# Optimization experiments

Measured on AMD Instinct MI355X. Metric: run time of the kernel, lower is better.

The kernel has to match this reference:

```python
"""Hybrid decoder block over all SEQ positions at once.

16 learned meta tokens (Hymba style) are prepended to the sequence. Each layer is one
pre-norm mixer sub-layer. A single combined input projection feeds two parallel causal
branches, each widened Mamba-style with a SiLU gate path:
  A) a multi-scale causal pooling mixer (PoolFormer style): trailing means over 2/4/8/16
     positions per channel group, minus the token, per-group linear map, per-channel scale;
  B) a chunked gated DeltaNet (Qwen3-Next style): short causal conv on q/k/v, L2-normalised
     q/k, per-head decay and beta, gated RMSNorm on the output.
Each branch is projected to D_MODEL, the branches are merged with per-channel sigmoid gates
(Griffin style), then one output projection and a residual add. A final RMSNorm follows and
the meta-token positions are dropped.

Inputs: x (BATCH, SEQ, D_MODEL) float32 plus learned parameters (stacked over DEPTH).
Output: (BATCH, SEQ, D_MODEL).
"""
import jax
import jax.numpy as jnp
from jax import lax
import numpy as np

D_MODEL = 2048
BATCH = 4
SEQ = 2048
DEPTH = 1

N_META = 16
POOL_GROUPS = 4
POOL_WINDOWS = (2, 4, 8, 16)
POOL_WIDTH = D_MODEL // 2
POOL_GROUP_DIM = POOL_WIDTH // POOL_GROUPS
DN_HEADS = 16
DN_HEAD_DIM = 128
DN_WIDTH = DN_HEADS * DN_HEAD_DIM
CONV_WIDTH = 4
CHUNK = 64
NORM_EPS = 1e-6
IN_SPLIT_SIZES = (POOL_WIDTH, POOL_WIDTH, DN_WIDTH, DN_WIDTH, DN_WIDTH, DN_WIDTH, DN_HEADS, DN_HEADS, D_MODEL, D_MODEL)
IN_COLS = 2 * POOL_WIDTH + 4 * DN_WIDTH + 2 * DN_HEADS + 2 * D_MODEL


def rmsnorm(x, w):
    xf = x.astype(jnp.float32)
    y = xf * lax.rsqrt(jnp.mean(xf * xf, axis=-1, keepdims=True) + NORM_EPS)
    return (y * w.astype(jnp.float32)).astype(x.dtype)


def l2norm(x):
    return x * lax.rsqrt(jnp.sum(x * x, axis=-1, keepdims=True) + NORM_EPS)


def causal_multiscale_pool(u, mix_w, scale):
    Bsz, L, _ = u.shape
    uf = u.astype(jnp.float32)
    csum = jnp.concatenate([jnp.zeros((Bsz, 1, POOL_WIDTH), jnp.float32), jnp.cumsum(uf, axis=1)], axis=1)
    t = jnp.arange(1, L + 1)
    pooled = []
    for gi, w in enumerate(POOL_WINDOWS):
        c = csum[..., gi * POOL_GROUP_DIM:(gi + 1) * POOL_GROUP_DIM]
        lag = jnp.pad(c, ((0, 0), (w, 0), (0, 0)))[:, :L + 1]
        cnt = jnp.minimum(t, w).astype(jnp.float32)[None, :, None]
        pooled.append((c[:, 1:] - lag[:, 1:]) / cnt)
    pooled = jnp.concatenate(pooled, axis=-1) - uf
    pooled = pooled.reshape(Bsz, L, POOL_GROUPS, POOL_GROUP_DIM)
    mixed = jnp.einsum('blgc,gcd->blgd', pooled, mix_w.astype(jnp.float32)).reshape(Bsz, L, POOL_WIDTH)
    return mixed * scale.astype(jnp.float32)


def causal_depthwise_conv_silu(x, w):
    K = w.shape[0]
    L = x.shape[1]
    xp = jnp.pad(x, ((0, 0), (K - 1, 0), (0, 0)))
    y = xp[:, K - 1:K - 1 + L] * w[K - 1]
    for kk in range(K - 1):
        y = y + xp[:, kk:kk + L] * w[kk]
    return jax.nn.silu(y)


def chunk_gated_delta_rule(q, k, v, beta, g):
    Bsz, Lp, H, Dk = q.shape
    Dv = v.shape[-1]
    N = Lp // CHUNK

    def to_chunks(t):
        return jnp.moveaxis(t.reshape((Bsz, N, CHUNK) + t.shape[2:]), 3, 1)

    q, k, v, beta, g = to_chunks(q), to_chunks(k), to_chunks(v), to_chunks(beta), to_chunks(g)
    gcum = jnp.cumsum(g, axis=-1)
    causal = jnp.tril(jnp.ones((CHUNK, CHUNK), bool))
    strict = jnp.tril(jnp.ones((CHUNK, CHUNK), bool), -1)
    diff = gcum[..., :, None] - gcum[..., None, :]
    decay = jnp.where(causal, jnp.exp(jnp.where(causal, diff, 0.0)), 0.0)
    k_beta = k * beta[..., None]
    v_beta = v * beta[..., None]
    lmat = jnp.where(strict, jnp.einsum('bhncd,bhnsd->bhncs', k_beta, k) * decay, 0.0)
    eye = jnp.eye(CHUNK, dtype=jnp.float32)
    tmat = lax.linalg.triangular_solve(eye + lmat, jnp.broadcast_to(eye, lmat.shape), left_side=True, lower=True)
    u_c = jnp.einsum('bhncs,bhnsd->bhncd', tmat, v_beta)
    w_c = jnp.einsum('bhncs,bhnsd->bhncd', tmat, k_beta * jnp.exp(gcum)[..., None])
    qk = jnp.where(causal, jnp.einsum('bhncd,bhnsd->bhncs', q, k) * decay, 0.0)
    q_dec = q * jnp.exp(gcum)[..., None]
    k_dec = k * jnp.exp(gcum[..., -1:] - gcum)[..., None]
    g_last = jnp.exp(gcum[..., -1])

    def step(S, xs):
        u_i, w_i, q_i, k_i, qk_i, gl_i = xs
        v_new = u_i - jnp.einsum('bhcd,bhde->bhce', w_i, S)
        o_i = jnp.einsum('bhcd,bhde->bhce', q_i, S) + jnp.einsum('bhcs,bhse->bhce', qk_i, v_new)
        S = S * gl_i[..., None, None] + jnp.einsum('bhcd,bhce->bhde', k_i, v_new)
        return S, o_i

    xs = tuple(jnp.moveaxis(t, 2, 0) for t in (u_c, w_c, q_dec, k_dec, qk, g_last))
    S0 = jnp.zeros((Bsz, H, Dk, Dv), jnp.float32)
    _, o = lax.scan(step, S0, xs)
    o = jnp.transpose(o, (1, 0, 3, 2, 4))
    return o.reshape(Bsz, Lp, H, Dv)


def gated_deltanet_branch(q, k, v, z, b, a, conv_w, A_log, dt_bias, norm_w):
    Bsz, L, _ = q.shape
    qkv = causal_depthwise_conv_silu(jnp.concatenate([q, k, v], axis=-1), conv_w)
    q, k, v = jnp.split(qkv.astype(jnp.float32), 3, axis=-1)
    heads = lambda t: t.reshape(Bsz, L, DN_HEADS, DN_HEAD_DIM)
    q = l2norm(heads(q)) * (DN_HEAD_DIM ** -0.5)
    k = l2norm(heads(k))
    v = heads(v)
    beta = jax.nn.sigmoid(b.astype(jnp.float32))
    g = -jnp.exp(A_log.astype(jnp.float32)) * jax.nn.softplus(a.astype(jnp.float32) + dt_bias.astype(jnp.float32))
    pad = (-N_META) % CHUNK
    front = lambda t: jnp.pad(t, ((0, 0), (pad, 0)) + ((0, 0),) * (t.ndim - 2))
    o = chunk_gated_delta_rule(front(q), front(k), front(v), front(beta), front(g))[:, pad:]
    o = rmsnorm(o, norm_w) * jax.nn.silu(heads(z.astype(jnp.float32)))
    return o.reshape(Bsz, L, DN_WIDTH)


def hybrid_layer(h, norm_w, w_in, conv_w, A_log, dt_bias, pool_mix, pool_scale, dn_norm_w, w_pool_out, w_dn_out, w_o):
    xn = rmsnorm(h, norm_w)
    proj = xn @ w_in
    splits = np.cumsum(IN_SPLIT_SIZES[:-1]).tolist()
    u_pool, z_pool, q, k, v, z_dn, b, a, gate_pool, gate_dn = jnp.split(proj, splits, axis=-1)
    y_pool = (causal_multiscale_pool(u_pool, pool_mix, pool_scale) * jax.nn.silu(z_pool.astype(jnp.float32))).astype(h.dtype)
    y_dn = gated_deltanet_branch(q, k, v, z_dn, b, a, conv_w, A_log, dt_bias, dn_norm_w).astype(h.dtype)
    merged = jax.nn.sigmoid(gate_pool) * (y_pool @ w_pool_out) + jax.nn.sigmoid(gate_dn) * (y_dn @ w_dn_out)
    return h + merged @ w_o


def setup_inputs(seed: int = 0) -> dict:
    key = jax.random.key(seed)
    ks = jax.random.split(key, 14)
    nrm = jax.random.normal
    x = nrm(ks[0], (BATCH, SEQ, D_MODEL), jnp.float32)
    meta_tokens = nrm(ks[1], (N_META, D_MODEL), jnp.float32)
    norm_w = 1.0 + 0.02 * nrm(ks[2], (DEPTH, D_MODEL), jnp.float32)
    w_in = nrm(ks[3], (DEPTH, D_MODEL, IN_COLS), jnp.float32) * D_MODEL ** -0.5
    conv_w = nrm(ks[4], (DEPTH, CONV_WIDTH, 3 * DN_WIDTH), jnp.float32) * CONV_WIDTH ** -0.5
    A_log = jnp.log(jax.random.uniform(ks[5], (DEPTH, DN_HEADS), jnp.float32, minval=1.0, maxval=16.0))
    dt = jnp.exp(jax.random.uniform(ks[6], (DEPTH, DN_HEADS), jnp.float32, minval=float(np.log(1e-3)), maxval=float(np.log(1e-1))))
    dt_bias = dt + jnp.log(-jnp.expm1(-dt))
    pool_mix = nrm(ks[7], (DEPTH, POOL_GROUPS, POOL_GROUP_DIM, POOL_GROUP_DIM), jnp.float32) * POOL_GROUP_DIM ** -0.5
    pool_scale = 1.0 + 0.02 * nrm(ks[8], (DEPTH, POOL_WIDTH), jnp.float32)
    dn_norm_w = 1.0 + 0.02 * nrm(ks[9], (DEPTH, DN_HEAD_DIM), jnp.float32)
    w_pool_out = nrm(ks[10], (DEPTH, POOL_WIDTH, D_MODEL), jnp.float32) * POOL_WIDTH ** -0.5
    w_dn_out = nrm(ks[11], (DEPTH, DN_WIDTH, D_MODEL), jnp.float32) * DN_WIDTH ** -0.5
    w_o = nrm(ks[12], (DEPTH, D_MODEL, D_MODEL), jnp.float32) * D_MODEL ** -0.5
    final_norm_w = 1.0 + 0.02 * nrm(ks[13], (D_MODEL,), jnp.float32)
    return {"x": x, "meta_tokens": meta_tokens, "norm_w": norm_w, "w_in": w_in, "conv_w": conv_w,
            "A_log": A_log, "dt_bias": dt_bias, "pool_mix": pool_mix, "pool_scale": pool_scale,
            "dn_norm_w": dn_norm_w, "w_pool_out": w_pool_out, "w_dn_out": w_dn_out, "w_o": w_o,
            "final_norm_w": final_norm_w}


def reference(x, meta_tokens, norm_w, w_in, conv_w, A_log, dt_bias, pool_mix, pool_scale, dn_norm_w, w_pool_out, w_dn_out, w_o, final_norm_w):
    Bsz = x.shape[0]
    meta = jnp.broadcast_to(meta_tokens.astype(x.dtype)[None], (Bsz, N_META, D_MODEL))
    h = jnp.concatenate([meta, x], axis=1)
    for i in range(DEPTH):
        h = hybrid_layer(h, norm_w[i], w_in[i], conv_w[i], A_log[i], dt_bias[i], pool_mix[i], pool_scale[i],
                         dn_norm_w[i], w_pool_out[i], w_dn_out[i], w_o[i])
    return rmsnorm(h[:, N_META:], final_norm_w)
```

## Files before the change

kernel.hip:

```cpp
#define MIX 0
#include <hip/hip_runtime.h>
#include <cstdint>
#include <cstdio>

typedef unsigned short bf16_t;
__device__ __forceinline__ float bf2f(bf16_t v) { return __uint_as_float(((unsigned)v) << 16); }
__device__ __forceinline__ bf16_t f2bf(float f) { unsigned u = __float_as_uint(f); return (bf16_t)((u + 0x7fffu + ((u >> 16) & 1u)) >> 16); }
__device__ __forceinline__ float sigmoidf_(float x) { return 1.f / (1.f + __expf(-x)); }
__device__ __forceinline__ float siluf_(float x) { return x / (1.f + __expf(-x)); }
__device__ __forceinline__ float softplusf_(float x) { return x > 20.f ? x : log1pf(__expf(x)); }

constexpr int DM = 2048, NB = 4, SEQ = 2048, NMETA = 16, LEXT = SEQ + NMETA;
constexpr int PW = 1024, PGD = 256, NH = 16, HD = 128, DNW = 2048, CHUNK = 64, NCH = 33, PADF = 48;
constexpr int INC = 14368;
constexpr int C_U = 0, C_ZP = 1024, C_Q = 2048, C_ZD = 8192, C_B = 10240, C_GP = 10272;
constexpr int MTOK = NB * SEQ;
constexpr int MROWS = MTOK + NMETA;
constexpr int MPAD = 8448;
constexpr int NPAD1 = 14592;
constexpr int YLD = 3072;
constexpr float EPS = 1e-6f;
constexpr int NUNITS = NB * NH * NCH;

constexpr size_t MiB = 1u << 20;
// ... 516 lines not shown
            else XB_SPIN(xb_ld(&bar[XB_TOPGEN]) == tg, bar);
            __builtin_amdgcn_fence(__ATOMIC_ACQUIRE, "agent");
            xb_add(&bar[XB_XGEN(b.x)], 1u);
            asm volatile("s_waitcnt vmcnt(0)" ::: "memory");
        } else {
            XB_SPIN(xb_ld(&bar[XB_XGEN(b.x)]) == gen, bar);
            __builtin_amdgcn_fence(__ATOMIC_ACQUIRE, "agent");
            asm volatile("s_waitcnt vmcnt(0)" ::: "memory");
        }
    }
    __syncthreads();
}

struct Args { const float* in[14]; float* out; unsigned char* ws; int ph_lo, ph_hi; };

struct Frame {
    LAS unsigned char* lds; int tid, lane, wave, vcu, G;
};

__device__ __forceinline__ void p0_transpose_item(const float* __restrict__ W, int N, int k0, int n0, bf16_t* __restrict__ WT, int ldt, int dn0, int koff, LAS float* scr, int lane) {
#pragma unroll 8
    for (int i = 0; i < 32; ++i) { const int kk = 2 * i + (lane >> 5); scr[kk * 33 + (lane & 31)] = W[(size_t)(k0 + kk) * N + n0 + (lane & 31)]; }
    LDS_WAIT(); asm volatile("" ::: "memory");
    const int c = lane & 7;
#pragma unroll
    for (int j = 0; j < 4; ++j) { const int n = (lane >> 3) + 8 * j; const LAS float* s = scr + (8 * c) * 33 + n;
        v4u o; o.x = pk2(s[0 * 33], s[1 * 33]); o.y = pk2(s[2 * 33], s[3 * 33]); o.z = pk2(s[4 * 33], s[5 * 33]); o.w = pk2(s[6 * 33], s[7 * 33]);
        *(v4u*)(WT + (size_t)(dn0 + n) * ldt + koff + k0 + 8 * c) = o; }
    LDS_WAIT(); asm volatile("" ::: "memory");
}
__device__ __forceinline__ void p0_prologue(Frame& F, const Args& a) {
    unsigned char* ws = a.ws;
    bf16_t *WinT = (bf16_t*)(ws + WS_WINT), *W2T = (bf16_t*)(ws + WS_W2T), *WoT = (bf16_t*)(ws + WS_WOT), *MixT = (bf16_t*)(ws + WS_MIXT), *XN = (bf16_t*)(ws + WS_XN);
    LAS float* scr = (LAS float*)(F.lds + RING_OFF + F.wave * 16384);
    const int gw = F.vcu * NWAVES + F.wave, NGW = F.G * NWAVES;
    constexpr int I_IN = (DM / 64) * (INC / 32), I_PO = (PW / 64) * (DM / 32), I_DN = (DNW / 64) * (DM / 32), I_WO = (DM / 64) * (DM / 32), I_MX = 4 * (PGD / 64) * (PGD / 32);
    constexpr int NITEMS = I_IN + I_PO + I_DN + I_WO + I_MX;
    for (int it = gw; it < NITEMS; it += NGW) {
        int r = it;
        if (r < I_IN) { const int nblk = INC / 32, kb = r / nblk, nb = r % nblk, n0 = 32 * nb;
            const int dn0 = n0 < C_B ? n0 : (n0 < C_GP ? 14336 + (n0 - C_B) : n0 - 32);
            p0_transpose_item(a.in[3], INC, 64 * kb, n0, WinT, DM, dn0, 0, scr, F.lane); continue; } r -= I_IN;
        if (r < I_PO) { const int nblk = DM / 32, kb = r / nblk, nb = r % nblk; p0_transpose_item(a.in[10], DM, 64 * kb, 32 * nb, W2T, YLD, 32 * nb, 0, scr, F.lane); continue; } r -= I_PO;
        if (r < I_DN) { const int nblk = DM / 32, kb = r / nblk, nb = r % nblk; p0_transpose_item(a.in[11], DM, 64 * kb, 32 * nb, W2T, YLD, 32 * nb, 1024, scr, F.lane); continue; } r -= I_DN;
        if (r < I_WO) { const int nblk = DM / 32, kb = r / nblk, nb = r % nblk; p0_transpose_item(a.in[12], DM, 64 * kb, 32 * nb, WoT, DM, 32 * nb, 0, scr, F.lane); continue; } r -= I_WO;
        { const int g = r / 32, rr = r % 32, kb = rr / 8, nb = rr % 8;
          p0_transpose_item(a.in[7] + (size_t)g * PGD * PGD, PGD, 64 * kb, 32 * nb, MixT + (size_t)g * PGD * PGD, PGD, 32 * nb, 0, scr, F.lane); }
    }
    const float* nw = a.in[2];
    for (int r = gw; r < MPAD + (NPAD1 - INC); r += NGW) {
        if (r >= MROWS) { bf16_t* o = r < MPAD ? XN + (size_t)r * DM : WinT + (size_t)(INC + (r - MPAD)) * DM;
#pragma unroll
            for (int j = 0; j < 4; ++j) *(v4u*)(o + 8 * F.lane + 512 * j) = (v4u){0u, 0u, 0u, 0u};
            continue; }
        const float* src = r < MTOK ? a.in[0] + (size_t)r * DM : a.in[1] + (size_t)(r - MTOK) * DM;
        f32x4 v[8]; float s = 0.f;
#pragma unroll
        for (int j = 0; j < 8; ++j) { v[j] = *(const f32x4*)(src + 4 * F.lane + 256 * j); s += (v[j].x * v[j].x + v[j].y * v[j].y) + (v[j].z * v[j].z + v[j].w * v[j].w); }
        const float rs = rsqrtf(wave_sum(s) * (1.f / DM) + EPS);
        unsigned long long* o8 = (unsigned long long*)(XN + (size_t)r * DM) + F.lane;
#pragma unroll
        for (int j = 0; j < 8; ++j) { const f32x4 w = *(const f32x4*)(nw + 4 * F.lane + 256 * j);
            o8[64 * j] = (unsigned long long)pk2(v[j].x * rs * w.x, v[j].y * rs * w.y) | ((unsigned long long)pk2(v[j].z * rs * w.z, v[j].w * rs * w.w) << 32); }
    }
}

template <int WIN>
__device__ __forceinline__ void p2_pool_item(const bf16_t* __restrict__ U, bf16_t* __restrict__ PO, int g, int rb, int c) {
    const int b = rb >> 8, t0 = (rb & 255) * 8, col = g * 256 + c * 8;
    pg8::u32x4 raw[WIN + 7];
#pragma unroll
    for (int j = 0; j < WIN + 7; ++j) { const int t = t0 - (WIN - 1) + j; const int row = t >= 0 ? b * SEQ + t : MTOK + NMETA + t; raw[j] = *(const pg8::u32x4*)(U + (size_t)row * 1024 + col); }
    f32x4 s0 = (f32x4){0.f, 0.f, 0.f, 0.f}, s1 = s0;
#pragma unroll
    for (int j = 0; j < WIN - 1; ++j) { f32x4 x0, x1; pg8::unpack8(raw[j], x0, x1); s0 += x0; s1 += x1; }
    constexpr float inv = 1.f / (float)WIN;
#pragma unroll
    for (int i = 0; i < 8; ++i) { f32x4 x0, x1; pg8::unpack8(raw[WIN - 1 + i], x0, x1); s0 += x0; s1 += x1;
        *(pg8::u32x4*)(PO + (size_t)(b * SEQ + t0 + i) * 1024 + col) = pg8::pack8(s0 * inv - x0, s1 * inv - x1);
        f32x4 y0, y1; pg8::unpack8(raw[i], y0, y1); s0 -= y0; s1 -= y1; }
}
__device__ __forceinline__ void p2_pool(Frame& F, const Args& a) {
    const bf16_t* U = (const bf16_t*)(a.ws + WS_U); bf16_t* PO = (bf16_t*)(a.ws + WS_POOLED);
    const int gw = F.vcu * NWAVES + F.wave, NGW = F.G * NWAVES;
    for (int wi = gw; wi < 4 * 512; wi += NGW) {
        const int g = wi >> 9, rb = (wi & 511) * 2 + (F.lane >> 5), c = F.lane & 31;
        if (g == 0) p2_pool_item<2>(U, PO, 0, rb, c); else if (g == 1) p2_pool_item<4>(U, PO, 1, rb, c); else if (g == 2) p2_pool_item<8>(U, PO, 2, rb, c); else p2_pool_item<16>(U, PO, 3, rb, c);
    }
}
__device__ __forceinline__ void p2_chunk_prep_simple(Frame& F, const Args& a) {
    const bf16_t* QKV = (const bf16_t*)(a.ws + WS_QKV); const float* BA = (const float*)(a.ws + WS_BA);
    const float *conv_w = a.in[4], *A_log = a.in[5], *dt_bias = a.in[6];
    bf16_t *NW = (bf16_t*)(a.ws + WS_CH_NW), *UU = (bf16_t*)(a.ws + WS_CH_U), *QD = (bf16_t*)(a.ws + WS_CH_QD), *KDT = (bf16_t*)(a.ws + WS_CH_KDT), *QK = (bf16_t*)(a.ws + WS_CH_QK);
    float* GL = (float*)(a.ws + WS_CH_GL);
    LAS float* sm = (LAS float*)(F.lds + RING_OFF);
    LAS float *q = sm, *k = q + 8192, *v = k + 8192, *Am = v + 8192, *Tm = Am + 4096;
    LAS float *beta = (LAS float*)(F.lds + XTRA_OFF), *gc = beta + 64;
    const int tid = F.tid, lane = F.lane, wv = F.wave;
    for (int cu = F.vcu; cu < NUNITS; cu += F.G) {
        const int n = cu % NCH, bh = cu / NCH, h = bh % NH, b = bh / NH, p0 = CHUNK * n - PADF;
        for (int idx = tid; idx < 64 * 384; idx += 512) {
            const int i = idx / 384, c3 = idx % 384, which = c3 >> 7, d = c3 & 127, col = which * 2048 + h * HD + d, p = p0 + i;
            float val = 0.f;
            if (p >= 0) { float s = 0.f;
                for (int kk = 0; kk < 4; ++kk) { const int pp = p - 3 + kk; if (pp >= 0) s += conv_w[kk * 6144 + col] * bf2f(QKV[(size_t)ext_row(b, pp) * 6144 + col]); }
                val = siluf_(s); }
            (which == 0 ? q : which == 1 ? k : v)[i * 128 + d] = val;
        }
        if (tid < 64) { const int p = p0 + tid; float be = 0.f, g = 0.f;
            if (p >= 0) { const int r = ext_row(b, p); be = sigmoidf_(BA[(size_t)r * 32 + h]); g = -__expf(A_log[h]) * softplusf_(BA[(size_t)r * 32 + 16 + h] + dt_bias[h]); }
            beta[tid] = be; gc[tid] = g; }
        __syncthreads();
        if (tid == 0) { float s = 0.f; for (int i = 0; i < 64; ++i) { s += gc[i]; gc[i] = s; } }
        for (int r = wv; r < 128; r += 8) {
            LAS float* row = (r < 64 ? q + r * 128 : k + (r - 64) * 128);
            const float a0 = row[lane], a1 = row[lane + 64];
            const float rs = rsqrtf(wave_sum(a0 * a0 + a1 * a1) + EPS) * (r < 64 ? 0.08838834764831845f : 1.f);
            row[lane] = a0 * rs; row[lane + 64] = a1 * rs;
        }
        __syncthreads();
        bf16_t* oQK = QK + (size_t)cu * 4096;
        for (int idx = tid; idx < 4096; idx += 512) {
            const int i = idx >> 6, j = idx & 63; float akk = 0.f, aqk = 0.f;
            if (j <= i) { for (int d = 0; d < 128; ++d) { const float kj = k[j * 128 + d]; akk += k[i * 128 + d] * kj; aqk += q[i * 128 + d] * kj; }
                const float dec = __expf(gc[i] - gc[j]); akk *= beta[i] * dec; aqk *= dec; }
            Am[idx] = j < i ? akk : 0.f; oQK[idx] = f2bf(j <= i ? aqk : 0.f);
        }
        __syncthreads();
        if (tid < 64) { const int c = tid;
            for (int i = 0; i < 64; ++i) { float s = (i == c) ? 1.f : 0.f; for (int j = c; j < i; ++j) s -= Am[i * 64 + j] * Tm[j * 64 + c]; Tm[i * 64 + c] = (i >= c) ? s : 0.f; } }
        __syncthreads();
        bf16_t *oNW = NW + (size_t)cu * 8192, *oU = UU + (size_t)cu * 8192, *oQD = QD + (size_t)cu * 8192, *oKDT = KDT + (size_t)cu * 8192;
        const float gl = gc[63];
        for (int idx = tid; idx < 8192; idx += 512) {
            const int i = idx >> 7, d = idx & 127; float su = 0.f, sw = 0.f;
            for (int j = 0; j <= i; ++j) { const float t = Tm[i * 64 + j] * beta[j]; su += t * v[j * 128 + d]; sw += t * __expf(gc[j]) * k[j * 128 + d]; }
            oU[d * 64 + i] = f2bf(su); oNW[idx] = f2bf(-sw);
            oQD[idx] = f2bf(q[idx] * __expf(gc[i]));
            oKDT[d * 64 + i] = f2bf(k[idx] * __expf(gl - gc[i]));
        }
        if (tid == 0) GL[cu] = __expf(gl);
        __syncthreads();
    }
}

typedef short bf16x8_t __attribute__((ext_vector_type(8)));
typedef unsigned u32x2_t __attribute__((ext_vector_type(2)));
typedef unsigned u32x4_t __attribute__((ext_vector_type(4)));
__device__ __forceinline__ u32x2_t pack4bf(f32x4 v) { u32x2_t r; r.x = pg8::cvt_pk_bf16(v[0], v[1]); r.y = pg8::cvt_pk_bf16(v[2], v[3]); return r; }

constexpr int QS_LD = 272, KT_LD = 144, AM_LD = 68;
constexpr int L_QS = 0, L_KS = 17408, L_KT = 34816, L_VT = 53248, L_AM = 71680, L_TM = 89088, L_TB = 106496, L_TW = 115712, L_XS = 124928;
static_assert(L_XS + 3 * 1152 <= RING_BYTES, "chunk-prep LDS map");
__device__ __forceinline__ void p2_chunk_prep_fast(Frame& F, const Args& a) {
    const bf16_t* QKV = (const bf16_t*)(a.ws + WS_QKV); const float* BA = (const float*)(a.ws + WS_BA);
    const float *conv_w = a.in[4], *A_log = a.in[5], *dt_bias = a.in[6];
    bf16_t *NW = (bf16_t*)(a.ws + WS_CH_NW), *UT = (bf16_t*)(a.ws + WS_CH_U), *QD = (bf16_t*)(a.ws + WS_CH_QD), *KDT = (bf16_t*)(a.ws + WS_CH_KDT), *QK = (bf16_t*)(a.ws + WS_CH_QK);
    float* GL = (float*)(a.ws + WS_CH_GL);
    LAS unsigned char* L = F.lds + RING_OFF;
    LAS float *Am = (LAS float*)(L + L_AM), *Tm = (LAS float*)(L + L_TM);
    LAS float *beta = (LAS float*)(F.lds + XTRA_OFF), *gc = beta + 64;
    const int tid = F.tid, lane = F.lane, w = F.wave, fr = lane & 15, fq = lane >> 4;
    for (int cu = F.vcu; cu < NUNITS; cu += F.G) {
        const int n = cu % NCH, bh = cu / NCH, h = bh % NH, b = bh / NH, p0 = CHUNK * n - PADF;
#pragma unroll 1
        for (int it = 0; it < 6; ++it) {
            const int item = tid + 512 * it, which = it >> 1, i = (item >> 4) & 63, d8 = (item & 15) * 8, col = which * 2048 + h * HD + d8, p = p0 + i;
            float v[8];
#pragma unroll
            for (int j = 0; j < 8; ++j) v[j] = 0.f;
            if (p >= 0) {
#pragma unroll
                for (int kk = 0; kk < 4; ++kk) { const int pp = p - 3 + kk;
                    if (pp >= 0) { pg8::f32x4 x0, x1; pg8::unpack8(*(const pg8::u32x4*)(QKV + (size_t)ext_row(b, pp) * 6144 + col), x0, x1);
                        const f32x4 w0 = *(const f32x4*)(conv_w + kk * 6144 + col), w1 = *(const f32x4*)(conv_w + kk * 6144 + col + 4);
#pragma unroll
                        for (int j = 0; j < 4; ++j) { v[j] += w0[j] * x0[j]; v[4 + j] += w1[j] * x1[j]; } } }
#pragma unroll
                for (int j = 0; j < 8; ++j) v[j] = siluf_(v[j]);
            }
            if (which < 2) { float ss = 0.f;
#pragma unroll
                for (int j = 0; j < 8; ++j) ss += v[j] * v[j];
                ss += __shfl_xor(ss, 1); ss += __shfl_xor(ss, 2); ss += __shfl_xor(ss, 4); ss += __shfl_xor(ss, 8);
                const float rs = rsqrtf(ss + EPS) * (which == 0 ? 0.08838834764831845f : 1.f);
#pragma unroll
                for (int j = 0; j < 8; ++j) v[j] *= rs; }
            const pg8::u32x4 pk = pg8::pack8((f32x4){v[0], v[1], v[2], v[3]}, (f32x4){v[4], v[5], v[6], v[7]});
            if (which < 2) *(LAS pg8::u32x4*)(L + (which == 0 ? L_QS : L_KS) + i * QS_LD + d8 * 2) = pk;
            if (which >= 1) { LAS unsigned char* T = L + (which == 1 ? L_KT : L_VT) + i * 2;
                const unsigned pw[4] = {pk.x, pk.y, pk.z, pk.w};
#pragma unroll
                for (int j = 0; j < 4; ++j) { *(LAS bf16_t*)(T + (d8 + 2 * j) * KT_LD) = (bf16_t)(pw[j] & 0xffffu); *(LAS bf16_t*)(T + (d8 + 2 * j + 1) * KT_LD) = (bf16_t)(pw[j] >> 16); } }
        }
        if (w == 7) {
            const int p = p0 + lane; float be = 0.f, g = 0.f;
            if (p >= 0) { const int r = ext_row(b, p); be = sigmoidf_(BA[(size_t)r * 32 + h]); g = -__expf(A_log[h]) * softplusf_(BA[(size_t)r * 32 + 16 + h] + dt_bias[h]); }
#pragma unroll
            for (int o = 1; o < 64; o <<= 1) { const float t = __shfl_up(g, o); if (lane >= o) g += t; }
            beta[lane] = be; gc[lane] = g;
        }
        __syncthreads();
        const float gl = gc[63];
        {
            const int kind = w >> 2, ti = w & 3;
            bf16x8_t af[4];
#pragma unroll
            for (int ks = 0; ks < 4; ++ks) af[ks] = *(const LAS bf16x8_t*)(L + L_KS + (16 * ti + fr) * QS_LD + (32 * ks + 8 * fq) * 2);
            bf16_t* oQK = QK + (size_t)cu * 4096;
#pragma unroll
            for (int tj = 0; tj < 4; ++tj) {
                if (kind == 0) {
                    if (tj > ti) continue;
                    f32x4 acc = (f32x4){0.f, 0.f, 0.f, 0.f};
#pragma unroll
                    for (int ks = 0; ks < 4; ++ks) acc = __builtin_amdgcn_mfma_f32_16x16x32_bf16(af[ks], *(const LAS bf16x8_t*)(L + L_KS + (16 * tj + fr) * QS_LD + (32 * ks + 8 * fq) * 2), acc, 0, 0, 0);
                    const int j = 16 * tj + fr; const float gj = gc[j];
#pragma unroll
                    for (int r = 0; r < 4; ++r) { const int i = 16 * ti + 4 * fq + r; Am[i * AM_LD + j] = j < i ? acc[r] * beta[i] * __expf(gc[i] - gj) : 0.f; }
                } else {
                    const int i = 16 * tj + fr; u32x2_t o = (u32x2_t){0u, 0u};
                    if (tj >= ti) {
                        f32x4 acc = (f32x4){0.f, 0.f, 0.f, 0.f};
#pragma unroll
                        for (int ks = 0; ks < 4; ++ks) acc = __builtin_amdgcn_mfma_f32_16x16x32_bf16(af[ks], *(const LAS bf16x8_t*)(L + L_QS + (16 * tj + fr) * QS_LD + (32 * ks + 8 * fq) * 2), acc, 0, 0, 0);
                        const float gi = gc[i];
#pragma unroll
                        for (int r = 0; r < 4; ++r) { const int j = 16 * ti + 4 * fq + r; acc[r] = j <= i ? acc[r] * __expf(gi - gc[j]) : 0.f; }
                        o = pack4bf(acc);
                    }
                    *(u32x2_t*)(oQK + i * 64 + 16 * ti + 4 * fq) = o;
                }
            }
        }
        __syncthreads();
        if (w == 0) {
            const int ab = fq, c = fr; float t[16];
#pragma unroll
            for (int r = 0; r < 16; ++r) { float s = (r == c) ? 1.f : 0.f;
#pragma unroll
                for (int m4 = 0; m4 < (r + 3) / 4; ++m4) { const f32x4 av = *(const LAS f32x4*)(Am + (16 * ab + r) * AM_LD + 16 * ab + 4 * m4);
#pragma unroll
                    for (int j = 0; j < 4; ++j) if (4 * m4 + j < r) s -= av[j] * t[4 * m4 + j]; }
                t[r] = s; Tm[(16 * ab + r) * AM_LD + 16 * ab + c] = s; }
        } else {
            bf16_t *oQD = QD + (size_t)cu * 8192, *oKDT = KDT + (size_t)cu * 8192;
            for (int idx = tid - 64; idx < 2048; idx += 448) {
                if (idx < 1024) { const int i = idx >> 4, d8 = (idx & 15) * 8; pg8::f32x4 x0, x1; pg8::unpack8(*(const LAS pg8::u32x4*)(L + L_QS + i * QS_LD + d8 * 2), x0, x1);
                    const float e = __expf(gc[i]); *(pg8::u32x4*)(oQD + i * 128 + d8) = pg8::pack8(x0 * e, x1 * e); }
                else { const int id = idx - 1024, d = id >> 3, i8 = (id & 7) * 8; pg8::f32x4 x0, x1; pg8::unpack8(*(const LAS pg8::u32x4*)(L + L_KT + d * KT_LD + i8 * 2), x0, x1);
#pragma unroll
                    for (int j = 0; j < 4; ++j) { x0[j] *= __expf(gl - gc[i8 + j]); x1[j] *= __expf(gl - gc[i8 + 4 + j]); }
                    *(pg8::u32x4*)(oKDT + d * 64 + i8) = pg8::pack8(x0, x1); }
            }
            if (tid == 64) GL[cu] = __expf(gl);
        }
        __syncthreads();
#pragma unroll
        for (int dd = 1; dd < 4; ++dd) {
            if (w < 4 - dd) {
                const int bb = w, ab = w + dd;
                f32x4 acc = (f32x4){0.f, 0.f, 0.f, 0.f};
                for (int c = bb; c < ab; ++c)
#pragma unroll
                    for (int ks = 0; ks < 4; ++ks) acc = __builtin_amdgcn_mfma_f32_16x16x4f32(Am[(16 * ab + fr) * AM_LD + 16 * c + 4 * ks + fq], Tm[(16 * c + 4 * ks + fq) * AM_LD + 16 * bb + fr], acc, 0, 0, 0);
                LAS float* Xs = (LAS float*)(L + L_XS + w * 1152);
#pragma unroll
                for (int r = 0; r < 4; ++r) Xs[(4 * fq + r) * 17 + fr] = acc[r];
                f32x4 acc2 = (f32x4){0.f, 0.f, 0.f, 0.f};
#pragma unroll
                for (int ks = 0; ks < 4; ++ks) acc2 = __builtin_amdgcn_mfma_f32_16x16x4f32(Tm[(16 * ab + fr) * AM_LD + 16 * ab + 4 * ks + fq], Xs[(4 * ks + fq) * 17 + fr], acc2, 0, 0, 0);
#pragma unroll
                for (int r = 0; r < 4; ++r) Tm[(16 * ab + 4 * fq + r) * AM_LD + 16 * bb + fr] = -acc2[r];
            }
            __syncthreads();
        }
        { const int i = tid >> 3, j8 = (tid & 7) * 8; f32x4 t0 = *(const LAS f32x4*)(Tm + i * AM_LD + j8), t1 = *(const LAS f32x4*)(Tm + i * AM_LD + j8 + 4); f32x4 b0, b1, w0, w1;
#pragma unroll
            for (int j = 0; j < 4; ++j) { const int ja = j8 + j, jb = j8 + 4 + j; const float ba = beta[ja], bb = beta[jb];
                b0[j] = ja <= i ? t0[j] * ba : 0.f; b1[j] = jb <= i ? t1[j] * bb : 0.f; w0[j] = b0[j] * __expf(gc[ja]); w1[j] = b1[j] * __expf(gc[jb]); }
            *(LAS pg8::u32x4*)(L + L_TB + i * KT_LD + j8 * 2) = pg8::pack8(b0, b1); *(LAS pg8::u32x4*)(L + L_TW + i * KT_LD + j8 * 2) = pg8::pack8(w0, w1); }
        __syncthreads();
        {
            bf16_t *oU = UT + (size_t)cu * 8192, *oNW = NW + (size_t)cu * 8192;
            bf16x8_t vf[2], kf[2];
#pragma unroll
            for (int ks = 0; ks < 2; ++ks) { vf[ks] = *(const LAS bf16x8_t*)(L + L_VT + (16 * w + fr) * KT_LD + (32 * ks + 8 * fq) * 2); kf[ks] = *(const LAS bf16x8_t*)(L + L_KT + (16 * w + fr) * KT_LD + (32 * ks + 8 * fq) * 2); }
#pragma unroll
            for (int mi = 0; mi < 4; ++mi) {
                f32x4 au = (f32x4){0.f, 0.f, 0.f, 0.f}, aw = (f32x4){0.f, 0.f, 0.f, 0.f};
#pragma unroll
                for (int ks = 0; ks < 2; ++ks) {
                    au = __builtin_amdgcn_mfma_f32_16x16x32_bf16(*(const LAS bf16x8_t*)(L + L_TB + (16 * mi + fr) * KT_LD + (32 * ks + 8 * fq) * 2), vf[ks], au, 0, 0, 0);
                    aw = __builtin_amdgcn_mfma_f32_16x16x32_bf16(kf[ks], *(const LAS bf16x8_t*)(L + L_TW + (16 * mi + fr) * KT_LD + (32 * ks + 8 * fq) * 2), aw, 0, 0, 0);
                }
                *(u32x2_t*)(oU + (16 * w + fr) * 64 + 16 * mi + 4 * fq) = pack4bf(au);
                *(u32x2_t*)(oNW + (16 * mi + fr) * 128 + 16 * w + 4 * fq) = pack4bf(-aw);
            }
        }
        __syncthreads();
    }
}

__device__ __forceinline__ void p3_scan_simple(Frame& F, const Args& a) {
    const bf16_t *NW = (const bf16_t*)(a.ws + WS_CH_NW), *UU = (const bf16_t*)(a.ws + WS_CH_U), *QD = (const bf16_t*)(a.ws + WS_CH_QD), *KDT = (const bf16_t*)(a.ws + WS_CH_KDT), *QK = (const bf16_t*)(a.ws + WS_CH_QK);
    const float* GL = (const float*)(a.ws + WS_CH_GL); bf16_t* O = (bf16_t*)(a.ws + WS_O);
    LAS float* sm = (LAS float*)(F.lds + RING_OFF);
    LAS float *nw = sm, *qd = sm + 8192, *kd = sm + 16384, *vn = sm + 24576;
    const int tid = F.tid, e = (tid >> 6) * 32 + (tid & 31), half = (tid >> 5) & 1, db = 64 * half; const bool act = tid < 256;
    for (int bh = F.vcu; bh < NB * NH; bh += F.G) {
        const int h = bh % NH, b = bh / NH;
        float S[64];
#pragma unroll
        for (int d = 0; d < 64; ++d) S[d] = 0.f;
        for (int n = 0; n < NCH; ++n) {
            const int cu = bh * NCH + n;
            for (int idx = tid; idx < 8192; idx += 512) { nw[idx] = bf2f(NW[(size_t)cu * 8192 + idx]); qd[idx] = bf2f(QD[(size_t)cu * 8192 + idx]);
                const int d = idx >> 6, i = idx & 63; kd[i * 128 + d] = bf2f(KDT[(size_t)cu * 8192 + idx]); }
            __syncthreads();
            const float gl = GL[cu];
            if (act) for (int i = 0; i < 64; ++i) { float s = 0.f;
#pragma unroll
                for (int d = 0; d < 64; ++d) s += nw[i * 128 + db + d] * S[d];
                s += __shfl_xor(s, 32); s += bf2f(UU[(size_t)cu * 8192 + e * 64 + i]);
                if (half == 0) vn[i * 128 + e] = s; }
            __syncthreads();
            if (act) {
                if (n > 0) for (int i = 0; i < 64; ++i) { float s = 0.f;
#pragma unroll
                    for (int d = 0; d < 64; ++d) s += qd[i * 128 + db + d] * S[d];
                    s += __shfl_xor(s, 32);
                    for (int j = 0; j <= i; ++j) s += bf2f(QK[(size_t)cu * 4096 + i * 64 + j]) * vn[j * 128 + e];
                    if (half == 0) O[(size_t)(b * SEQ + 64 * (n - 1) + i) * DNW + h * HD + e] = f2bf(s); }
#pragma unroll
                for (int d = 0; d < 64; ++d) S[d] *= gl;
                for (int i = 0; i < 64; ++i) { const float vi = vn[i * 128 + e];
#pragma unroll
                    for (int d = 0; d < 64; ++d) S[d] += kd[i * 128 + db + d] * vi; }
            }
            __syncthreads();
        }
    }
}


struct ScanOps { bf16x8_t a[4], x[2], kd[2]; float gl; };
constexpr int ST_LD = 272, VT_LD = 144;
template <int PROBE>
__device__ __forceinline__ void p3_scan_fast(Frame& F, const Args& a) {
    const bf16_t *NW = (const bf16_t*)(a.ws + WS_CH_NW), *UT = (const bf16_t*)(a.ws + WS_CH_U), *QD = (const bf16_t*)(a.ws + WS_CH_QD), *KDT = (const bf16_t*)(a.ws + WS_CH_KDT), *QK = (const bf16_t*)(a.ws + WS_CH_QK);
    const float* GL = (const float*)(a.ws + WS_CH_GL); bf16_t* O = (bf16_t*)(a.ws + (PROBE ? WS_Y : WS_O));
    LAS unsigned char* ST = F.lds + RING_OFF; LAS unsigned char* VT = ST + 32 * ST_LD;
    const int w = F.wave, lane = F.lane, fr = lane & 15, fq = lane >> 4, mt = w & 3; const bool vw = w < 4;
    for (int unit = F.vcu; unit < NB * NH * 4; unit += F.G) {
        const int bh = unit >> 2, s = unit & 3, h = bh % NH, b = bh / NH;
        f32x4 accS[2] = {(f32x4){0.f, 0.f, 0.f, 0.f}, (f32x4){0.f, 0.f, 0.f, 0.f}};
        for (int i = F.tid; i < 32 * ST_LD / 4; i += 512) ((LAS unsigned*)ST)[i] = 0u;
        __syncthreads();
        const bf16_t* Asrc = (vw ? NW : QD) + (16 * mt + fr) * 128 + 8 * fq;
        const bf16_t* Ksrc = KDT + (16 * w + fr) * 64 + 8 * fq;
        const bf16_t* Xsrc = vw ? UT + (32 * s + fr) * 64 + 16 * mt + 8 * (fq >> 1) : QK + (16 * mt + fr) * 64 + 8 * fq;
        const size_t xstride = vw ? 8192 : 4096; const int xstep = vw ? 16 * 64 : 32; const bool hiq = (fq & 1) != 0;
#define SCAN_LOAD(ops, n_) do { const size_t cu_ = (size_t)(bh * NCH + (PROBE != 0 ? 0 : (n_))); \
        _Pragma("unroll") for (int ks = 0; ks < 4; ++ks) (ops).a[ks] = *(const bf16x8_t*)(Asrc + cu_ * 8192 + 32 * ks); \
        _Pragma("unroll") for (int ks = 0; ks < 2; ++ks) (ops).kd[ks] = *(const bf16x8_t*)(Ksrc + cu_ * 8192 + 32 * ks); \
        (ops).x[0] = *(const bf16x8_t*)(Xsrc + cu_ * xstride); (ops).x[1] = *(const bf16x8_t*)(Xsrc + cu_ * xstride + xstep); \
        (ops).gl = GL[cu_]; } while (0)
#define SCAN_STEP(ops, n_) do { \
        f32x4 acc[2]; \
        _Pragma("unroll") for (int n2 = 0; n2 < 2; ++n2) { const unsigned u0_ = hiq ? (unsigned)__builtin_bit_cast(u32x4_t, (ops).x[n2]).z : (unsigned)__builtin_bit_cast(u32x4_t, (ops).x[n2]).x, u1_ = hiq ? (unsigned)__builtin_bit_cast(u32x4_t, (ops).x[n2]).w : (unsigned)__builtin_bit_cast(u32x4_t, (ops).x[n2]).y; \
            acc[n2] = vw ? (f32x4){__uint_as_float(u0_ << 16), __uint_as_float(u0_ & 0xffff0000u), __uint_as_float(u1_ << 16), __uint_as_float(u1_ & 0xffff0000u)} : (f32x4){0.f, 0.f, 0.f, 0.f}; } \
        _Pragma("unroll") for (int ks = 0; ks < 4; ++ks) _Pragma("unroll") for (int n2 = 0; n2 < 2; ++n2) \
            acc[n2] = __builtin_amdgcn_mfma_f32_16x16x32_bf16((ops).a[ks], *(const LAS bf16x8_t*)(ST + (16 * n2 + fr) * ST_LD + (32 * ks + 8 * fq) * 2), acc[n2], 0, 0, 0); \
        if (vw) { _Pragma("unroll") for (int n2 = 0; n2 < 2; ++n2) *(LAS u32x2_t*)(VT + (16 * n2 + fr) * VT_LD + (16 * mt + 4 * fq) * 2) = pack4bf(acc[n2]); } \
        __syncthreads(); \
        bf16x8_t bV[2][2]; \
        _Pragma("unroll") for (int n2 = 0; n2 < 2; ++n2) _Pragma("unroll") for (int ks = 0; ks < 2; ++ks) bV[n2][ks] = *(const LAS bf16x8_t*)(VT + (16 * n2 + fr) * VT_LD + (32 * ks + 8 * fq) * 2); \
        if (!vw) { _Pragma("unroll") for (int n2 = 0; n2 < 2; ++n2) _Pragma("unroll") for (int ks = 0; ks < 2; ++ks) acc[n2] = __builtin_amdgcn_mfma_f32_16x16x32_bf16((ops).x[ks], bV[n2][ks], acc[n2], 0, 0, 0); \
            if ((n_) > 0 && PROBE != 2) { bf16_t* op = O + (size_t)(b * SEQ + 64 * ((n_) - 1) + 16 * mt + 4 * fq) * DNW + h * HD + 32 * s + fr; \
                _Pragma("unroll") for (int n2 = 0; n2 < 2; ++n2) _Pragma("unroll") for (int r = 0; r < 4; ++r) op[(size_t)r * DNW + 16 * n2] = f2bf(acc[n2][r]); } } \
        _Pragma("unroll") for (int n2 = 0; n2 < 2; ++n2) { accS[n2] = accS[n2] * (ops).gl; \
            _Pragma("unroll") for (int ks = 0; ks < 2; ++ks) accS[n2] = __builtin_amdgcn_mfma_f32_16x16x32_bf16((ops).kd[ks], bV[n2][ks], accS[n2], 0, 0, 0); \
            *(LAS u32x2_t*)(ST + (16 * n2 + fr) * ST_LD + (16 * w + 4 * fq) * 2) = pack4bf(accS[n2]); } \
        __syncthreads(); } while (0)
        ScanOps opA, opB, opC;
        SCAN_LOAD(opA, 0); SCAN_LOAD(opB, 1);
        for (int n = 0; n < NCH; n += 3) {
            SCAN_LOAD(opC, n + 2); SCAN_STEP(opA, n);
            SCAN_LOAD(opA, n + 3 < NCH ? n + 3 : NCH - 1); SCAN_STEP(opB, n + 1);
            SCAN_LOAD(opB, n + 4 < NCH ? n + 4 : NCH - 1); SCAN_STEP(opC, n + 2);
        }
#undef SCAN_LOAD
#undef SCAN_STEP
    }
}

__device__ __forceinline__ void p3b_gnorm(Frame& F, const Args& a) {
    const bf16_t *O = (const bf16_t*)(a.ws + WS_O), *SZD = (const bf16_t*)(a.ws + WS_SZD); bf16_t* Y = (bf16_t*)(a.ws + WS_Y); const float* w = a.in[9];
    const int gw = F.vcu * NWAVES + F.wave, NGW = F.G * NWAVES, lane = F.lane;
    const float w0 = w[2 * lane], w1 = w[2 * lane + 1];
    for (int it = gw; it < MTOK * NH; it += NGW) {
        const size_t base = (size_t)(it >> 4) * DNW + (it & 15) * HD + 2 * lane, yb = (size_t)(it >> 4) * YLD + 1024 + (it & 15) * HD + 2 * lane;
        const unsigned ov = *(const unsigned*)(O + base), zv = *(const unsigned*)(SZD + base);
        const float a0 = __uint_as_float(ov << 16), a1 = __uint_as_float(ov & 0xffff0000u);
        const float rs = rsqrtf(wave_sum(a0 * a0 + a1 * a1) * (1.f / HD) + EPS);
        *(unsigned*)(Y + yb) = pk2(a0 * rs * w0 * __uint_as_float(zv << 16), a1 * rs * w1 * __uint_as_float(zv & 0xffff0000u));
    }
}

__device__ __forceinline__ void p6_final(Frame& F, const Args& a) {
    const float* w = a.in[13]; float* out = a.out;
    const int gw = F.vcu * NWAVES + F.wave, NGW = F.G * NWAVES;
    for (int r = gw; r < MTOK; r += NGW) {
        float* row = out + (size_t)r * DM;
        f32x4 v[8]; float s = 0.f;
#pragma unroll
        for (int j = 0; j < 8; ++j) { v[j] = *(const f32x4*)(row + 4 * F.lane + 256 * j); s += (v[j].x * v[j].x + v[j].y * v[j].y) + (v[j].z * v[j].z + v[j].w * v[j].w); }
        const float rs = rsqrtf(wave_sum(s) * (1.f / DM) + EPS);
#pragma unroll
        for (int j = 0; j < 8; ++j) { const f32x4 ww = *(const f32x4*)(w + 4 * F.lane + 256 * j); *(f32x4*)(row + 4 * F.lane + 256 * j) = v[j] * rs * ww; }
    }
}

struct PoolMixOrder {
    int G, c;
    __device__ bool next(int i, pg8::Unit& u) const { const int L = i * G + c; if (L >= 128) return false; u.pm = L >> 2; u.pn = L & 3; u.aoff = (L & 3) * 256; u.boff = 0; u.nt = 4; u.mode = 0; return true; }
};
struct MergeOrder {
    pg8::StaticOrder so;
    __device__ bool next(int i, pg8::Unit& u) const { if (!so.next(i >> 1, u)) return false; if ((i & 1) == 0) { u.nt = 16; u.mode = 0; } else { u.aoff = 1024; u.boff = 1024; u.nt = 32; u.mode = 1; } return true; }
};

constexpr int NPHASE = 8;
__global__ void __launch_bounds__(NWAVES * 64, 2) mega_fwd(Args args) {
    extern __shared__ __attribute__((aligned(16))) unsigned char lds[];
    Frame F;
    F.lds = (LAS unsigned char*)lds;
    F.tid = threadIdx.x; F.lane = F.tid & 63; F.wave = __builtin_amdgcn_readfirstlane(F.tid >> 6);
    F.G = gridDim.x; { const int bx = blockIdx.x; F.vcu = (F.G % 8 == 0) ? (bx % 8) * (F.G / 8) + bx / 8 : bx; }
    unsigned char* ws = args.ws;
    for (int u = F.tid; u < (LDS_BYTES - LDSCTL_OFF) / 4; u += NWAVES * 64) ((LAS unsigned*)(F.lds + LDSCTL_OFF))[u] = 0u;
    __syncthreads();
    const int lo = args.ph_lo, hi = args.ph_hi;
    XcdBarrier bar; bar.bar = (unsigned*)(ws + WS_CTL) + CW_BAR; bar.x = 0; bar.st = nullptr;
    if (hi - lo > 1 || DUP_MASK) bar = xcd_barrier_post((unsigned*)(ws + WS_CTL) + CW_BAR, (volatile LAS unsigned*)(F.lds + MISC_OFF) + 8);
#define DUP(k) ((DUP_MASK >> (k)) & 1)
#define PHASE(k, ...) do { if (lo <= (k) && (k) < hi) { __VA_ARGS__ if (DUP(k)) { xcd_barrier(bar); __VA_ARGS__ } if ((k) + 1 < hi) xcd_barrier(bar); } } while (0)
    PHASE(0, p0_prologue(F, args););
    PHASE(1, {
        pg8::Gemm g{(const bf16_t*)(ws + WS_XN), (const bf16_t*)(ws + WS_WINT), DM, DM}; pg8::StaticOrder S; S.init(MPAD / 256, NPAD1 / 256, DM / 64, F.G, (int)blockIdx.x);
        pg8::EpiProj E{(bf16_t*)(ws + WS_U), (bf16_t*)(ws + WS_SZP), (bf16_t*)(ws + WS_QKV), (bf16_t*)(ws + WS_SZD), (bf16_t*)(ws + WS_GATES), (float*)(ws + WS_BA)};
        pg8::gemm_phase<pg8::EpiProj, pg8::StaticOrder, true>(F.lds + RING_OFF, g, S, E); });
    PHASE(2, p2_pool(F, args); if (SIMPLE_PREP) p2_chunk_prep_simple(F, args); else p2_chunk_prep_fast(F, args););
    #ifndef SCAN_PROBE
// ... 88 lines not shown
```

Before: 1.109 ms.

## Restructure DeltaNet chunk-prep conv with register prefetch, sliding window, swizzled transpose

The chunk-prep phase now gives each of six waves a contiguous range of chunk units. Each thread loads an 11-row sliding window of QKV into registers and prefetches the next unit's window while the current one is processed, so the 4-tap conv reuses loaded rows instead of re-reading them per tap. Conv weights are cached in LDS per head. The K/V transpose into LDS is done with register packing plus XOR-swizzled 16-byte stores instead of scalar 2-byte stores, and all readers use the new swizzled layout. This adds register pressure, assumes a 256-block grid (u_hi is 0 otherwise), and loads a redundant window on the last unit.

```diff
diff --git a/kernel.hip b/kernel.hip
--- a/kernel.hip
+++ b/kernel.hip
@@ -692,6 +692,8 @@
 constexpr int QS_LD = 272, KT_LD = 144, AM_LD = 68;
 constexpr int L_QS = 0, L_KS = 17408, L_KT = 34816, L_VT = 53248, L_AM = 71680, L_TM = 89088, L_TB = 106496, L_TW = 115712, L_XS = 124928;
 static_assert(L_XS + 3 * 1152 <= RING_BYTES, "chunk-prep LDS map");
+__device__ __forceinline__ int ktoff(int d, int chunk) { return d * KT_LD + ((chunk ^ ((d >> 3) & 7)) << 4); }
+struct PrepRaw { pg8::u32x4 x[11]; };
 __device__ __forceinline__ void p2_chunk_prep_fast(Frame& F, const Args& a) {
     const bf16_t* QKV = (const bf16_t*)(a.ws + WS_QKV); const float* BA = (const float*)(a.ws + WS_BA);
     const float *conv_w = a.in[4], *A_log = a.in[5], *dt_bias = a.in[6];
@@ -701,37 +703,52 @@
     LAS float *Am = (LAS float*)(L + L_AM), *Tm = (LAS float*)(L + L_TM);
     LAS float *beta = (LAS float*)(F.lds + XTRA_OFF), *gc = beta + 64;
     const int tid = F.tid, lane = F.lane, w = F.wave, fr = lane & 15, fq = lane >> 4;
-    for (int cu = F.vcu; cu < NUNITS; cu += F.G) {
+    const int which = w >> 1, ib = (4 * w + fq) & 7, d8 = 8 * fr; const bool cvt = w < 6;
+    const int u_lo = (33 * F.vcu) / 4, u_hi = F.G == 256 ? (33 * (F.vcu + 1)) / 4 : 0;
+#define PREP_LOAD(R, cu_) do { const int n_ = (cu_) % NCH, bh_ = (cu_) / NCH, h_ = bh_ % NH, b_ = bh_ / NH, colx = which * 2048 + h_ * HD + d8; \
+        _Pragma("unroll") for (int j = 0; j < 11; ++j) { int pp = CHUNK * n_ - PADF + 8 * ib - 3 + j; pp = pp < 0 ? 0 : pp; (R).x[j] = *(const pg8::u32x4*)(QKV + (size_t)ext_row(b_, pp) * 6144 + colx); } \
+        } while (0)
+    LAS float* cw = (LAS float*)(F.lds + XTRA_OFF + 1024);
+    PrepRaw raw; int hcur = -1;
+    if (cvt && u_lo < u_hi) PREP_LOAD(raw, u_lo);
+    for (int cu = u_lo; cu < u_hi; ++cu) {
         const int n = cu % NCH, bh = cu / NCH, h = bh % NH, b = bh / NH, p0 = CHUNK * n - PADF;
-#pragma unroll 1
-        for (int it = 0; it < 6; ++it) {
-            const int item = tid + 512 * it, which = it >> 1, i = (item >> 4) & 63, d8 = (item & 15) * 8, col = which * 2048 + h * HD + d8, p = p0 + i;
-            float v[8];
-#pragma unroll
-            for (int j = 0; j < 8; ++j) v[j] = 0.f;
-            if (p >= 0) {
-#pragma unroll
-                for (int kk = 0; kk < 4; ++kk) { const int pp = p - 3 + kk;
-                    if (pp >= 0) { pg8::f32x4 x0, x1; pg8::unpack8(*(const pg8::u32x4*)(QKV + (size_t)ext_row(b, pp) * 6144 + col), x0, x1);
-                        const f32x4 w0 = *(const f32x4*)(conv_w + kk * 6144 + col), w1 = *(const f32x4*)(conv_w + kk * 6144 + col + 4);
-#pragma unroll
-                        for (int j = 0; j < 4; ++j) { v[j] += w0[j] * x0[j]; v[4 + j] += w1[j] * x1[j]; } } }
-#pragma unroll
-                for (int j = 0; j < 8; ++j) v[j] = siluf_(v[j]);
+        if (h != hcur) { hcur = h; for (int i = tid; i < 4 * 384; i += 512) { const int kk = i / 384, c = i % 384; cw[i] = conv_w[kk * 6144 + (c >> 7) * 2048 + h * HD + (c & 127)]; } __syncthreads(); }
+        if (cvt) {
+            unsigned tr[8][4];
+            f32x4 cwr[8];
+#pragma unroll
+            for (int kk = 0; kk < 4; ++kk) { cwr[2 * kk] = *(const LAS f32x4*)(cw + kk * 384 + which * 128 + d8); cwr[2 * kk + 1] = *(const LAS f32x4*)(cw + kk * 384 + which * 128 + d8 + 4); }
+#pragma unroll
+            for (int ii = 0; ii < 8; ++ii) {
+                float v[8];
+#pragma unroll
+                for (int j = 0; j < 8; ++j) v[j] = 0.f;
+#pragma unroll
+                for (int kk = 0; kk < 4; ++kk) { const bool ok = p0 + 8 * ib + ii - 3 + kk >= 0; f32x4 x0, x1; pg8::unpack8(raw.x[ii + kk], x0, x1);
+#pragma unroll
+                    for (int j = 0; j < 4; ++j) { v[j] += ok ? cwr[2 * kk][j] * x0[j] : 0.f; v[4 + j] += ok ? cwr[2 * kk + 1][j] * x1[j] : 0.f; } }
+#pragma unroll
+                for (int j = 0; j < 8; ++j) v[j] = v[j] * pg8::fast_sigmoid(v[j]);
+                if (which < 2) { float ss = 0.f;
+#pragma unroll
+                    for (int j = 0; j < 8; ++j) ss += v[j] * v[j];
+                    ss += __shfl_xor(ss, 1); ss += __shfl_xor(ss, 2); ss += __shfl_xor(ss, 4); ss += __shfl_xor(ss, 8);
+                    const float rs = rsqrtf(ss + EPS) * (which == 0 ? 0.08838834764831845f : 1.f);
+#pragma unroll
+                    for (int j = 0; j < 8; ++j) v[j] *= rs; }
+                const pg8::u32x4 pk = pg8::pack8((f32x4){v[0], v[1], v[2], v[3]}, (f32x4){v[4], v[5], v[6], v[7]});
+                if (which < 2) *(LAS pg8::u32x4*)(L + (which == 0 ? L_QS : L_KS) + (8 * ib + ii) * QS_LD + d8 * 2) = pk;
+                tr[ii][0] = pk.x; tr[ii][1] = pk.y; tr[ii][2] = pk.z; tr[ii][3] = pk.w;
             }
-            if (which < 2) { float ss = 0.f;
-#pragma unroll
-                for (int j = 0; j < 8; ++j) ss += v[j] * v[j];
-                ss += __shfl_xor(ss, 1); ss += __shfl_xor(ss, 2); ss += __shfl_xor(ss, 4); ss += __shfl_xor(ss, 8);
-                const float rs = rsqrtf(ss + EPS) * (which == 0 ? 0.08838834764831845f : 1.f);
-#pragma unroll
-                for (int j = 0; j < 8; ++j) v[j] *= rs; }
-            const pg8::u32x4 pk = pg8::pack8((f32x4){v[0], v[1], v[2], v[3]}, (f32x4){v[4], v[5], v[6], v[7]});
-            if (which < 2) *(LAS pg8::u32x4*)(L + (which == 0 ? L_QS : L_KS) + i * QS_LD + d8 * 2) = pk;
-            if (which >= 1) { LAS unsigned char* T = L + (which == 1 ? L_KT : L_VT) + i * 2;
-                const unsigned pw[4] = {pk.x, pk.y, pk.z, pk.w};
-#pragma unroll
-                for (int j = 0; j < 4; ++j) { *(LAS bf16_t*)(T + (d8 + 2 * j) * KT_LD) = (bf16_t)(pw[j] & 0xffffu); *(LAS bf16_t*)(T + (d8 + 2 * j + 1) * KT_LD) = (bf16_t)(pw[j] >> 16); } }
+            if (which >= 1) { LAS unsigned char* T = L + (which == 1 ? L_KT : L_VT);
+#pragma unroll
+                for (int dj = 0; dj < 8; ++dj) { pg8::u32x4 o;
+                    const int q = dj >> 1;
+                    if (dj & 1) { o.x = (tr[0][q] >> 16) | (tr[1][q] & 0xffff0000u); o.y = (tr[2][q] >> 16) | (tr[3][q] & 0xffff0000u); o.z = (tr[4][q] >> 16) | (tr[5][q] & 0xffff0000u); o.w = (tr[6][q] >> 16) | (tr[7][q] & 0xffff0000u); }
+                    else { o.x = (tr[0][q] & 0xffffu) | (tr[1][q] << 16); o.y = (tr[2][q] & 0xffffu) | (tr[3][q] << 16); o.z = (tr[4][q] & 0xffffu) | (tr[5][q] << 16); o.w = (tr[6][q] & 0xffffu) | (tr[7][q] << 16); }
+                    *(LAS pg8::u32x4*)(T + ktoff(d8 + dj, ib)) = o; } }
+            if (cu + 1 < u_hi) PREP_LOAD(raw, cu + 1); else PREP_LOAD(raw, cu);
         }
         if (w == 7) {
             const int p = p0 + lane; float be = 0.f, g = 0.f;
@@ -788,7 +805,7 @@
             for (int idx = tid - 64; idx < 2048; idx += 448) {
                 if (idx < 1024) { const int i = idx >> 4, d8 = (idx & 15) * 8; pg8::f32x4 x0, x1; pg8::unpack8(*(const LAS pg8::u32x4*)(L + L_QS + i * QS_LD + d8 * 2), x0, x1);
                     const float e = __expf(gc[i]); *(pg8::u32x4*)(oQD + i * 128 + d8) = pg8::pack8(x0 * e, x1 * e); }
-                else { const int id = idx - 1024, d = id >> 3, i8 = (id & 7) * 8; pg8::f32x4 x0, x1; pg8::unpack8(*(const LAS pg8::u32x4*)(L + L_KT + d * KT_LD + i8 * 2), x0, x1);
+                else { const int id = idx - 1024, d = id >> 3, i8 = (id & 7) * 8; pg8::f32x4 x0, x1; pg8::unpack8(*(const LAS pg8::u32x4*)(L + L_KT + ktoff(d, i8 >> 3)), x0, x1);
 #pragma unroll
                     for (int j = 0; j < 4; ++j) { x0[j] *= __expf(gl - gc[i8 + j]); x1[j] *= __expf(gl - gc[i8 + 4 + j]); }
                     *(pg8::u32x4*)(oKDT + d * 64 + i8) = pg8::pack8(x0, x1); }
@@ -825,7 +842,7 @@
             bf16_t *oU = UT + (size_t)cu * 8192, *oNW = NW + (size_t)cu * 8192;
             bf16x8_t vf[2], kf[2];
 #pragma unroll
-            for (int ks = 0; ks < 2; ++ks) { vf[ks] = *(const LAS bf16x8_t*)(L + L_VT + (16 * w + fr) * KT_LD + (32 * ks + 8 * fq) * 2); kf[ks] = *(const LAS bf16x8_t*)(L + L_KT + (16 * w + fr) * KT_LD + (32 * ks + 8 * fq) * 2); }
+            for (int ks = 0; ks < 2; ++ks) { vf[ks] = *(const LAS bf16x8_t*)(L + L_VT + ktoff(16 * w + fr, 4 * ks + fq)); kf[ks] = *(const LAS bf16x8_t*)(L + L_KT + ktoff(16 * w + fr, 4 * ks + fq)); }
 #pragma unroll
             for (int mi = 0; mi < 4; ++mi) {
                 f32x4 au = (f32x4){0.f, 0.f, 0.f, 0.f}, aw = (f32x4){0.f, 0.f, 0.f, 0.f};
@@ -840,6 +857,7 @@
         }
         __syncthreads();
     }
+#undef PREP_LOAD
 }
 
 __device__ __forceinline__ void p3_scan_simple(Frame& F, const Args& a) {
```

New measurement: 1.051 ms. -5.3%, faster.
